# Kernel optimization log

Hardware: AMD Instinct MI355X
Metric: run time of the kernel (lower is better)

## Reference

```python
"""Hybrid streaming-encoder trunk.

DEPTH layers, each: RMSNorm -> one combined input projection whose columns are split among four
parallel token mixers (A: chunk-band attention with clipped relative-position bias, B: multi-head latent
attention with decoupled rotary key, C: forgetting attention, D: Conformer convolution module) ->
per-branch projection to D_MODEL -> per-channel sigmoid-gated sum -> output projection -> residual;
then RMSNorm -> squared-ReLU MLP -> residual. A final RMSNorm closes the trunk.

Inputs: x (BATCH, SEQ, D_MODEL) float32, positions (BATCH, SEQ) int32 (absolute stream positions, used
by the rotary key of mixer B), per-layer parameters stacked on a leading DEPTH axis.
Output: (BATCH, SEQ, D_MODEL).
"""
import jax, jax.numpy as jnp
from jax import lax
import numpy as np

D_MODEL = 1024
BATCH = 4
SEQ = 4096
DEPTH = 2

CHUNK = 64
Q_BLOCK = 128
HEAD_DIM = 64
NORM_EPS = 1e-6

A_HEADS = 4
A_W = A_HEADS * HEAD_DIM
A_LEFT_CHUNKS = 8
A_MAX_REL = 128

B_HEADS = 4
B_Q_LORA = 256
B_KV_LORA = 128
B_NOPE = 64
B_ROPE = 32
B_V = 64
ROPE_THETA = 10000.0

C_HEADS = 4
C_W = C_HEADS * HEAD_DIM
FORGET_BIAS_MEAN = 3.0

CONV_CH = 256
CONV_K = 31

N_BRANCH = 4
BRANCH_W = 256
D_FF = 4 * D_MODEL

IN_SPLITS = (A_W, A_W, A_W,
             B_Q_LORA, B_KV_LORA, B_ROPE,
             C_W, C_W, C_W, C_HEADS,
             CONV_CH, CONV_CH)
IN_COLS = sum(IN_SPLITS)


def _normal(key, shape, scale):
    return scale * jax.random.normal(key, shape, jnp.float32)


def rms_norm(x, g):
    xf = x.astype(jnp.float32)
    y = xf * lax.rsqrt(jnp.mean(xf * xf, axis=-1, keepdims=True) + NORM_EPS)
    return (y * g.astype(jnp.float32)).astype(x.dtype)


def layer_norm(x, g, b):
    xf = x.astype(jnp.float32)
    mu = jnp.mean(xf, axis=-1, keepdims=True)
    xc = xf - mu
    var = jnp.mean(xc * xc, axis=-1, keepdims=True)
    y = xc * lax.rsqrt(var + NORM_EPS) * g.astype(jnp.float32) + b.astype(jnp.float32)
    return y.astype(x.dtype)


def apply_rope(x, positions):
    half = x.shape[-1] // 2
    inv_freq = 1.0 / (ROPE_THETA ** (jnp.arange(half, dtype=jnp.float32) / half))
    ang = positions.astype(jnp.float32)[..., None] * inv_freq
    if x.ndim == 4:
        ang = ang[:, :, None, :]
    cos, sin = jnp.cos(ang), jnp.sin(ang)
    xf = x.astype(jnp.float32)
    x1, x2 = xf[..., :half], xf[..., half:]
    return jnp.concatenate([x1 * cos - x2 * sin, x2 * cos + x1 * sin], axis=-1).astype(x.dtype)


def chunk_band_attention(q, k, v, rel_table):
    """Each chunk of CHUNK queries attends to its own chunk and the A_LEFT_CHUNKS previous chunks.
    q, k, v: (B, S, H, D); rel_table: (H, 2*A_MAX_REL+1). Returns (B, S, H, D)."""
    b, s, h, d = q.shape
    nc = s // CHUNK
    w = A_LEFT_CHUNKS + 1
    qc = q.reshape(b, nc, CHUNK, h, d)

    def band(t):
        tc = t.reshape(b, nc, CHUNK, h, t.shape[-1])
        tp = jnp.pad(tc, ((0, 0), (A_LEFT_CHUNKS, 0), (0, 0), (0, 0), (0, 0)))
        return jnp.concatenate([tp[:, j:j + nc] for j in range(w)], axis=2)

    kb, vb = band(k), band(v)
    key_chunk = jnp.arange(nc)[:, None] + jnp.arange(w)[None, :] - A_LEFT_CHUNKS
    valid = jnp.repeat(key_chunk >= 0, CHUNK, axis=1)
    rel = (jnp.arange(CHUNK)[:, None] + A_LEFT_CHUNKS * CHUNK) - jnp.arange(w * CHUNK)[None, :]
    rel_idx = jnp.clip(rel, -A_MAX_REL, A_MAX_REL) + A_MAX_REL
    bias = rel_table[:, rel_idx].astype(jnp.float32)
    scores = jnp.einsum('bcqhd,bckhd->bchqk', qc, kb).astype(jnp.float32) * (d ** -0.5)
    scores = scores + bias[None, None]
    scores = jnp.where(valid[None, :, None, None, :], scores, -jnp.inf)
    p = jax.nn.softmax(scores, axis=-1).astype(v.dtype)
    out = jnp.einsum('bchqk,bckhd->bcqhd', p, vb)
    return out.reshape(b, s, h, -1)


def block_causal_attention(q, k, v, causal_unit, log_forget_cum=None):
    """Dense softmax attention swept in Q_BLOCK query blocks. Key s is visible to query t iff
    s // causal_unit <= t // causal_unit (causal_unit=CHUNK: chunk-causal, 1: per-frame causal).
    If log_forget_cum (B, S, H) is given, logits get F[t] - F[s] = sum_{s<j<=t} log f_j.
    q, k: (B, S, H, Dk); v: (B, S, H, Dv). Returns (B, S, H, Dv)."""
    b, s, h, dk = q.shape
    nb = s // Q_BLOCK
    scale = dk ** -0.5
    key_unit = jnp.arange(s) // causal_unit
    qb = q.reshape(b, nb, Q_BLOCK, h, dk).swapaxes(0, 1)
    starts = jnp.arange(nb) * Q_BLOCK

    def attend(q_blk, start, f_blk):
        sc = jnp.einsum('bqhd,bkhd->bhqk', q_blk, k).astype(jnp.float32) * scale
        if f_blk is not None:
            f_k = log_forget_cum.transpose(0, 2, 1)[:, :, None, :]
            sc = sc + f_blk.transpose(0, 2, 1)[..., None] - f_k
        q_unit = (start + jnp.arange(Q_BLOCK)) // causal_unit
        mask = key_unit[None, :] <= q_unit[:, None]
        sc = jnp.where(mask[None, None], sc, -jnp.inf)
        p = jax.nn.softmax(sc, axis=-1).astype(v.dtype)
        return jnp.einsum('bhqk,bkhd->bqhd', p, v)

    if log_forget_cum is None:
        out = lax.map(lambda xs: attend(xs[0], xs[1], None), (qb, starts))
    else:
        fb = log_forget_cum.reshape(b, nb, Q_BLOCK, h).swapaxes(0, 1)
        out = lax.map(lambda xs: attend(xs[0], xs[1], xs[2]), (qb, starts, fb))
    return out.swapaxes(0, 1).reshape(b, s, h, -1)


def hybrid_layer(x, positions, g_mix, w_in, w_gate, b_gate, rel_bias, g_q_lat, w_uq, g_kv_lat, w_ukv,
                 b_forget, w_dw, b_dw, g_conv_ln, b_conv_ln, w_branch, w_o, g_ffn, w_up, w_down):
    b, s, _ = x.shape
    h = rms_norm(x, g_mix)
    split_points = [int(i) for i in np.cumsum(IN_SPLITS)[:-1]]
    (a_q, a_k, a_v, b_qlat, b_kvlat, b_krope,
     c_q, c_k, c_v, c_f, d_val, d_gate) = jnp.split(h @ w_in, split_points, axis=-1)

    def heads(t, n):
        return t.reshape(b, s, n, -1)

    out_a = chunk_band_attention(heads(a_q, A_HEADS), heads(a_k, A_HEADS), heads(a_v, A_HEADS), rel_bias)

    q = (rms_norm(b_qlat, g_q_lat) @ w_uq).reshape(b, s, B_HEADS, B_NOPE + B_ROPE)
    q = jnp.concatenate([q[..., :B_NOPE], apply_rope(q[..., B_NOPE:], positions)], axis=-1)
    kv = (rms_norm(b_kvlat, g_kv_lat) @ w_ukv).reshape(b, s, B_HEADS, B_NOPE + B_V)
    k_rot = apply_rope(b_krope, positions)
    k = jnp.concatenate([kv[..., :B_NOPE],
                         jnp.broadcast_to(k_rot[:, :, None, :], (b, s, B_HEADS, B_ROPE))], axis=-1)
    out_b = block_causal_attention(q, k, kv[..., B_NOPE:], CHUNK)

    log_f = jax.nn.log_sigmoid(c_f.astype(jnp.float32) + b_forget.astype(jnp.float32))
    f_cum = jnp.cumsum(log_f, axis=1)
    out_c = block_causal_attention(heads(c_q, C_HEADS), heads(c_k, C_HEADS), heads(c_v, C_HEADS), 1, f_cum)

    u = d_val * jax.nn.sigmoid(d_gate)
    u = lax.conv_general_dilated(u, w_dw[:, None, :], window_strides=(1,), padding=[(CONV_K - 1, 0)],
                                 dimension_numbers=('NWC', 'WIO', 'NWC'),
                                 feature_group_count=CONV_CH) + b_dw
    out_d = jax.nn.silu(layer_norm(u, g_conv_ln, b_conv_ln))

    branches = jnp.stack([out_a.reshape(b, s, BRANCH_W), out_b.reshape(b, s, BRANCH_W),
                          out_c.reshape(b, s, BRANCH_W), out_d], axis=2)
    proj = jnp.einsum('bsnc,ncd->bsnd', branches, w_branch)
    gates = jax.nn.sigmoid(h @ w_gate + b_gate).reshape(b, s, N_BRANCH, D_MODEL)
    x = x + jnp.sum(gates * proj, axis=2) @ w_o

    hf = rms_norm(x, g_ffn)
    x = x + jnp.square(jax.nn.relu(hf @ w_up)) @ w_down
    return x


def setup_inputs(seed: int = 0) -> dict:
    key = jax.random.key(seed)
    ks = jax.random.split(key, 24)
    L = DEPTH
    x = _normal(ks[0], (BATCH, SEQ, D_MODEL), 1.0)
    offset = jax.random.randint(ks[1], (BATCH, 1), 0, 4 * SEQ, dtype=jnp.int32)
    positions = offset + jnp.arange(SEQ, dtype=jnp.int32)[None, :]
    return dict(
        x=x,
        positions=positions,
        g_mix=1.0 + _normal(ks[2], (L, D_MODEL), 0.05),
        w_in=_normal(ks[3], (L, D_MODEL, IN_COLS), D_MODEL ** -0.5),
        w_gate=_normal(ks[4], (L, D_MODEL, N_BRANCH * D_MODEL), D_MODEL ** -0.5),
        b_gate=_normal(ks[5], (L, N_BRANCH * D_MODEL), 0.02),
        rel_bias=_normal(ks[6], (L, A_HEADS, 2 * A_MAX_REL + 1), 0.2),
        g_q_lat=1.0 + _normal(ks[7], (L, B_Q_LORA), 0.05),
        w_uq=_normal(ks[8], (L, B_Q_LORA, B_HEADS * (B_NOPE + B_ROPE)), B_Q_LORA ** -0.5),
        g_kv_lat=1.0 + _normal(ks[9], (L, B_KV_LORA), 0.05),
        w_ukv=_normal(ks[10], (L, B_KV_LORA, B_HEADS * (B_NOPE + B_V)), B_KV_LORA ** -0.5),
        b_forget=FORGET_BIAS_MEAN + _normal(ks[11], (L, C_HEADS), 0.5),
        w_dw=_normal(ks[12], (L, CONV_K, CONV_CH), CONV_K ** -0.5),
        b_dw=_normal(ks[13], (L, CONV_CH), 0.02),
        g_conv_ln=1.0 + _normal(ks[14], (L, CONV_CH), 0.05),
        b_conv_ln=_normal(ks[15], (L, CONV_CH), 0.02),
        w_branch=_normal(ks[16], (L, N_BRANCH, BRANCH_W, D_MODEL), BRANCH_W ** -0.5),
        w_o=_normal(ks[17], (L, D_MODEL, D_MODEL), D_MODEL ** -0.5),
        g_ffn=1.0 + _normal(ks[18], (L, D_MODEL), 0.05),
        w_up=_normal(ks[19], (L, D_MODEL, D_FF), D_MODEL ** -0.5),
        w_down=_normal(ks[20], (L, D_FF, D_MODEL), D_FF ** -0.5),
        g_final=1.0 + _normal(ks[21], (D_MODEL,), 0.05),
    )


def reference(x, positions, g_mix, w_in, w_gate, b_gate, rel_bias, g_q_lat, w_uq, g_kv_lat, w_ukv,
              b_forget, w_dw, b_dw, g_conv_ln, b_conv_ln, w_branch, w_o, g_ffn, w_up, w_down, g_final):
    for l in range(DEPTH):
        x = hybrid_layer(x, positions, g_mix[l], w_in[l], w_gate[l], b_gate[l], rel_bias[l],
                         g_q_lat[l], w_uq[l], g_kv_lat[l], w_ukv[l], b_forget[l], w_dw[l], b_dw[l],
                         g_conv_ln[l], b_conv_ln[l], w_branch[l], w_o[l], g_ffn[l], w_up[l], w_down[l])
    return rms_norm(x, g_final)
```

## Files before the change

kernel.hip:

```cpp
#include <hip/hip_runtime.h>
#include <hip/hip_cooperative_groups.h>
#include <cstdio>
#include <cstdint>
namespace cg = cooperative_groups;

#define LAS __attribute__((address_space(3)))
typedef unsigned short bf16_t;
typedef short bf16x8 __attribute__((ext_vector_type(8)));
typedef short s16x4 __attribute__((ext_vector_type(4)));
typedef float f32x4 __attribute__((ext_vector_type(4)));
typedef float f32x16 __attribute__((ext_vector_type(16)));
typedef unsigned u32x4 __attribute__((ext_vector_type(4)));
typedef unsigned u32x2 __attribute__((ext_vector_type(2)));
typedef float f32x2_t __attribute__((ext_vector_type(2)));
typedef __bf16 bf16x2_t __attribute__((ext_vector_type(2)));

constexpr int NB = 4, SEQ = 4096, DM = 1024, TOK = NB * SEQ, DFF = 4096, INC = 2468, PLD = 2560;
constexpr int C_AQ = 0, C_AK = 256, C_AV = 512, C_BQL = 768, C_BKVL = 1024, C_BKR = 1152, C_CQ = 1184, C_CK = 1440, C_CV = 1696, C_CF = 1952, C_DV = 1956, C_DG = 2212;
constexpr float LOG2E = 1.4426950408889634f;
constexpr float EPS = 1e-6f;
constexpr size_t MiB = 1u << 20;
constexpr size_t WS_W1T = 4 * MiB, WS_W2T = 12 * MiB, WS_XN = 20 * MiB, WS_PROJ = 52 * MiB, WS_XA = 52 * MiB, WS_H = 116 * MiB;
constexpr size_t WS_QKVB = 132 * MiB, WS_MIXED = 132 * MiB, WS_BR = 164 * MiB, WS_LAT = 196 * MiB, WS_U = 208 * MiB;
constexpr size_t WS_WINT = 216 * MiB, WS_WGT = 221 * MiB, WS_WLT = 229 * MiB, WS_WBT = 230 * MiB, WS_WOT = 238 * MiB;
// ... 254 lines not shown
        }
    }
};

template <class Epi, class Sched>
__device__ __forceinline__ void gemm_phase(LAS unsigned char* lds, const int lda, const int ldb, const Sched& S, const Epi& E) {
    const int tid = fresh_tid(), wid = __builtin_amdgcn_readfirstlane(tid >> 6), lane = tid & 63, wr = wid >> 2, wc = wid & 3, fr = lane & 15, fq = lane >> 4;
    unsigned voffA[2], voffB[2];
#pragma unroll
    for (int i = 0; i < 2; ++i) { int R, C; stage_rc(tid * 16 + i * 8192, R, C); const int Rb = Epi::PERM ? ((R & ~31) + perm32(R & 31)) : R;
        voffA[i] = (unsigned)(R * lda + C) * 2u; voffB[i] = (unsigned)(Rb * ldb + C) * 2u; }
    const size_t kstep = (size_t)(BK * 2);
    const size_t hstepA = (size_t)HALF * lda * 2, hstepB = (size_t)HALF * ldb * 2;
    const unsigned ldsw = (unsigned)wid * 1024u;
    const int aoff = lds_byte(wr * 64 + fr, fq * 8), boff = lds_byte(wc * 32 + fr, fq * 8);
#define PG8_SA(b, h) (((b) * 2 + (h)) * HTB)
#define PG8_SB(b, h) ((4 + (b) * 2 + (h)) * HTB)
#define PG8_STAGE(bufoff, gbase, voff) do { _Pragma("unroll") for (int _i = 0; _i < 2; ++_i) \
        __builtin_amdgcn_global_load_lds((const unsigned*)((const char*)(gbase) + (voff)[_i]), (LAS unsigned*)(lds + (bufoff) + ldsw + _i * 8192), 16, 0, 0); } while (0)
#define PG8_LDA(dst, b, h) do { _Pragma("unroll") for (int m = 0; m < 4; ++m) _Pragma("unroll") for (int k = 0; k < 2; ++k) dst[m][k] = *(const LAS bf16x8*)(lds + PG8_SA(b, h) + aoff + m * 2048 + k * 1024); } while (0)
#define PG8_LDB(dst, b, h) do { _Pragma("unroll") for (int n = 0; n < 2; ++n) _Pragma("unroll") for (int k = 0; k < 2; ++k) dst[n][k] = *(const LAS bf16x8*)(lds + PG8_SB(b, h) + boff + n * 2048 + k * 1024); } while (0)
#define PG8_MMA(ai, bj, At, Bt) do { __builtin_amdgcn_s_setprio(1); _Pragma("unroll") for (int m = 0; m < 4; ++m) _Pragma("unroll") for (int n = 0; n < 2; ++n) _Pragma("unroll") for (int k = 0; k < 2; ++k) \
        acc[ai][bj][m][n] = __builtin_amdgcn_mfma_f32_16x16x32_bf16(Bt[n][k], At[m][k], acc[ai][bj][m][n], 0, 0, 0); __builtin_amdgcn_s_setprio(0); } while (0)
#define PG8_WAIT_V(n) asm volatile("s_waitcnt vmcnt(" #n ")" ::: "memory")
#define PG8_WAIT_L(n) asm volatile("s_waitcnt lgkmcnt(" #n ")" ::: "memory")
#define PG8_BAR __builtin_amdgcn_s_barrier()
#define PG8_SCHED __builtin_amdgcn_sched_barrier(0)
    Unit cur, nxt; int ui = 0;
    if (!S.next(0, cur)) return;
    f32x4 acc[2][2][4][2];
#pragma unroll
    for (int a = 0; a < 2; ++a)
#pragma unroll
        for (int b = 0; b < 2; ++b)
#pragma unroll
            for (int m = 0; m < 4; ++m)
#pragma unroll
                for (int n = 0; n < 2; ++n) acc[a][b][m][n] = (f32x4){0.f, 0.f, 0.f, 0.f};
    bf16x8 At[4][2], B0[2][2], B1[2][2];
    typename Epi::State est;
    const char* cA = cur.a; const char* cB = cur.b;
    PG8_STAGE(PG8_SB(0, 0), cB, voffB); PG8_STAGE(PG8_SB(0, 1), cB + hstepB, voffB); PG8_STAGE(PG8_SA(0, 0), cA, voffA); PG8_STAGE(PG8_SA(0, 1), cA + hstepA, voffA);
    if (wr == 1) PG8_BAR;
    PG8_WAIT_V(2); PG8_BAR;
    PG8_STAGE(PG8_SB(1, 0), cB + kstep, voffB); PG8_STAGE(PG8_SA(1, 0), cA + kstep, voffA); PG8_STAGE(PG8_SB(1, 1), cB + hstepB + kstep, voffB);
    PG8_WAIT_V(6); PG8_BAR;
    for (;;) {
        const bool has_next = S.next(ui + 1, nxt);
        const char* nA = has_next ? nxt.a : cA; const char* nB = has_next ? nxt.b : cB;
        const int nt = cur.nt;
        for (int t = 0; t < nt; t += 2) {
            const bool last = (t == nt - 2);
            const char* a1 = cA + (size_t)(t + 1) * kstep;
            const char* a2 = last ? nA : cA + (size_t)(t + 2) * kstep; const char* b2 = last ? nB : cB + (size_t)(t + 2) * kstep;
            const char* a3 = a2 + kstep; const char* b3 = b2 + kstep;
            PG8_LDB(B0, 0, 0); PG8_LDB(B1, 0, 1); PG8_SCHED; PG8_LDA(At, 0, 0); PG8_STAGE(PG8_SA(1, 1), a1 + hstepA, voffA);
            PG8_WAIT_V(8); PG8_WAIT_L(0); PG8_BAR; PG8_MMA(0, 0, At, B0); PG8_MMA(0, 1, At, B1); PG8_BAR; PG8_SCHED;
            PG8_LDA(At, 0, 1); PG8_STAGE(PG8_SB(0, 0), b2, voffB); PG8_STAGE(PG8_SB(0, 1), b2 + hstepB, voffB); PG8_STAGE(PG8_SA(0, 0), a2, voffA);
            PG8_WAIT_V(8); PG8_WAIT_L(0); PG8_BAR; PG8_MMA(1, 0, At, B0); PG8_MMA(1, 1, At, B1); PG8_BAR; PG8_SCHED;
            PG8_LDB(B0, 1, 0); PG8_LDB(B1, 1, 1); PG8_SCHED; PG8_LDA(At, 1, 0); PG8_STAGE(PG8_SA(0, 1), a2 + hstepA, voffA);
            PG8_WAIT_V(8); PG8_WAIT_L(0); PG8_BAR; PG8_MMA(0, 0, At, B0); PG8_MMA(0, 1, At, B1); PG8_BAR; PG8_SCHED;
            PG8_LDA(At, 1, 1); PG8_STAGE(PG8_SB(1, 0), b3, voffB); PG8_STAGE(PG8_SB(1, 1), b3 + hstepB, voffB); PG8_STAGE(PG8_SA(1, 0), a3, voffA);
            PG8_WAIT_V(8); PG8_WAIT_L(0); PG8_BAR; PG8_MMA(1, 0, At, B0); PG8_MMA(1, 1, At, B1); PG8_BAR; PG8_SCHED;
        }
        if (wr == 0) PG8_BAR;
        E(acc, est, cur, wr, wc, fr, fq);
        if (!has_next) break;
#pragma unroll
        for (int a = 0; a < 2; ++a)
#pragma unroll
            for (int b = 0; b < 2; ++b)
#pragma unroll
                for (int m = 0; m < 4; ++m)
#pragma unroll
                    for (int n = 0; n < 2; ++n) acc[a][b][m][n] = (f32x4){0.f, 0.f, 0.f, 0.f};
        cur = nxt; cA = nA; cB = nB; ++ui;
        if (wr == 1) PG8_BAR;
    }
    PG8_WAIT_V(0);
    PG8_BAR;
#undef PG8_SA
#undef PG8_SB
#undef PG8_STAGE
#undef PG8_LDA
#undef PG8_LDB
#undef PG8_MMA
#undef PG8_WAIT_V
#undef PG8_WAIT_L
#undef PG8_BAR
#undef PG8_SCHED
}
}

namespace att {
constexpr int VP = 144;
typedef short v4i16_t __attribute__((ext_vector_type(4)));
__device__ __forceinline__ int crow(int i, int h) { return (i & 3) + 8 * (i >> 2) + 4 * h; }
__device__ __forceinline__ s16x4 vtr(const LAS unsigned char* p) { return __builtin_bit_cast(s16x4, __builtin_amdgcn_ds_read_tr16_b64_v4i16((LAS v4i16_t*)p)); }
#define MFMA32(a, b, c) __builtin_amdgcn_mfma_f32_32x32x16_bf16((a), (b), (c), 0, 0, 0)

template <int MODE>
__device__ __forceinline__ void unit(int layer, int b, int h, int qb, LAS unsigned char* lds) {
    const cargs_t ap = get_args();
    unsigned char* const ws_ = ap->ws;
    constexpr int DK = MODE == 1 ? 96 : 64, ND = DK / 16, KP = DK * 2 + 16, KBUF = 64 * KP, VBUF = 64 * VP;
    LAS unsigned char* Ks = lds; LAS unsigned char* Vs = lds + 2 * KBUF;
    LAS float* Fs = (LAS float*)(lds + 2 * KBUF + 2 * VBUF); LAS float* Tab = Fs + 128;
    const int tid = fresh_tid(), lane = tid & 63, wid = __builtin_amdgcn_readfirstlane(tid >> 6), r = lane & 31, hh = lane >> 5;
    const size_t tok0 = (size_t)b * SEQ;
    const int qw = qb * 256 + wid * 32, qc = qw >> 6;
    const bf16_t* PROJ = (const bf16_t*)(ws_ + WS_PROJ); const bf16_t* QKVB = (const bf16_t*)(ws_ + WS_QKVB); const bf16_t* KROT = (const bf16_t*)(ws_ + WS_KROT);
    const float* FCUM = (const float*)(ws_ + WS_FCUM) + (size_t)(b * 4 + h) * SEQ;
    bf16_t* BR = (bf16_t*)(ws_ + WS_BR);
    const bf16_t *Qp, *Kp, *Vp; int ldq, ldk;
    if (MODE == 0) { Qp = PROJ + C_AQ + h * 64; Kp = PROJ + C_AK + h * 64; Vp = PROJ + C_AV + h * 64; ldq = PLD; ldk = PLD; }
    else if (MODE == 2) { Qp = PROJ + C_CQ + h * 64; Kp = PROJ + C_CK + h * 64; Vp = PROJ + C_CV + h * 64; ldq = PLD; ldk = PLD; }
    else { Qp = QKVB + h * 96; Kp = QKVB + 512 + h * 128; Vp = Kp + 64; ldq = 1024; ldk = 1024; }
    const int t_lo = (MODE == 0) ? (qb * 4 - 8 > 0 ? qb * 4 - 8 : 0) : 0, t_hi = qb * 4 + 4;
    const float cs = (MODE == 1 ? 0.10206207261596577f : 0.125f) * LOG2E;

    u32x4 kregA, vregA, kr2A, kregB, vregB, kr2B; float fregA = 0.f, fregB = 0.f;
    const int srow = tid >> 3, sch = tid & 7;
#define ATT_LOAD(j, X) do { const int jl_ = (j) < t_lo ? t_lo : (j); const size_t trow = tok0 + (size_t)jl_ * 64; \
        kreg##X = *(const u32x4*)(Kp + (trow + srow) * ldk + sch * 8); vreg##X = *(const u32x4*)(Vp + (trow + srow) * ldk + sch * 8); \
        if (MODE == 1) { kr2##X = *(const u32x4*)(KROT + (trow + ((tid >> 2) & 63)) * 32 + (tid & 3) * 8); } \
        if (MODE == 2) { freg##X = FCUM[jl_ * 64 + (tid & 63)]; } } while (0)
#define ATT_STORE(s, X) do { *(LAS u32x4*)(Ks + (s) * KBUF + srow * KP + sch * 16) = kreg##X; *(LAS u32x4*)(Vs + (s) * VBUF + srow * VP + sch * 16) = vreg##X; \
        if (MODE == 1) { if (tid < 256) *(LAS u32x4*)(Ks + (s) * KBUF + (tid >> 2) * KP + 128 + (tid & 3) * 16) = kr2##X; } \
        if (MODE == 2) { if (tid < 64) Fs[(s) * 64 + tid] = freg##X * LOG2E; } } while (0)

    ATT_LOAD(t_hi - 1, A);
    ATT_LOAD(t_hi - 2, B);
    if (MODE == 0) { if (tid < 257) Tab[tid] = ap->rel_bias[(size_t)(layer * 4 + h) * 257 + tid] * LOG2E; }
    bf16x8 qf[ND];
    { const bf16_t* qrow = Qp + (tok0 + qw + r) * ldq;
#pragma unroll
      for (int d0 = 0; d0 < ND; ++d0) qf[d0] = *(const bf16x8*)(qrow + d0 * 16 + hh * 8); }
    if (MODE == 1) {
        const float pos = (float)ap->pos[tok0 + qw + r];
#pragma unroll
        for (int j = 0; j < 8; ++j) {
            const float invf = exp2f(-(float)(8 * hh + j) * 0.8304820237218406f);
            const float ang = pos * invf, kk = rintf(ang * 0.15915494309189535f);
            float rem = fmaf(-kk, 6.2831854820251465f, ang); rem = fmaf(kk, 1.7484555e-7f, rem);
            const float sn = __sinf(rem), cn = __cosf(rem);
            const float x1 = bf2f((unsigned short)qf[4][j]), x2 = bf2f((unsigned short)qf[5][j]);
            const unsigned w = pk2(x1 * cn - x2 * sn, x2 * cn + x1 * sn);
            qf[4][j] = (short)(w & 0xffffu); qf[5][j] = (short)(w >> 16);
        }
    }
    float fq = 0.f;
    if (MODE == 2) fq = FCUM[qw + r] * LOG2E;
    float m_run = -INFINITY, l_run = 0.f;
    f32x16 o0, o1;
#pragma unroll
    for (int i = 0; i < 16; ++i) { o0[i] = 0.f; o1[i] = 0.f; }
    ATT_STORE(0, A);
    __syncthreads();
    const int i16 = lane & 15, vq = i16 >> 2, vp = i16 & 3, vblk = (lane >> 4) & 1;
    const int voff = (4 * hh + vq) * VP + vblk * 32 + vp * 8;

    auto compute = [&](const int j, const int s) __attribute__((always_inline)) {
        const bool active = (MODE == 0) ? (j <= qc && j >= qc - 8) : (j <= qc);
        if (active) {
            const LAS unsigned char* kb = Ks + s * KBUF + r * KP + hh * 16;
            f32x16 p0, p1;
#pragma unroll
            for (int i = 0; i < 16; ++i) { p0[i] = 0.f; p1[i] = 0.f; }
#pragma unroll
            for (int d0 = 0; d0 < ND; ++d0) {
                const bf16x8 kf0 = *(const LAS bf16x8*)(kb + d0 * 32), kf1 = *(const LAS bf16x8*)(kb + 32 * KP + d0 * 32);
                p0 = MFMA32(kf0, qf[d0], p0); p1 = MFMA32(kf1, qf[d0], p1);
            }
            if (MODE == 0) {
                const int delta = qc - j;
                if (delta >= 3) { const float cb = Tab[256];
#pragma unroll
                    for (int i = 0; i < 16; ++i) { p0[i] = fmaf(p0[i], cs, cb); p1[i] = fmaf(p1[i], cs, cb); }
                } else { const int brel = 64 * delta + (qw & 63) + r + 128;
#pragma unroll
                    for (int i = 0; i < 16; ++i) { const int kj = crow(i, hh); int i0 = brel - kj, i1 = brel - kj - 32;
                        i0 = i0 < 0 ? 0 : (i0 > 256 ? 256 : i0); i1 = i1 < 0 ? 0 : (i1 > 256 ? 256 : i1);
                        p0[i] = fmaf(p0[i], cs, Tab[i0]); p1[i] = fmaf(p1[i], cs, Tab[i1]); }
                }
            } else if (MODE == 1) {
#pragma unroll
                for (int i = 0; i < 16; ++i) { p0[i] *= cs; p1[i] *= cs; }
            } else {
                const LAS float* fs = Fs + s * 64 + 4 * hh;
#pragma unroll
                for (int g = 0; g < 4; ++g) { const f32x4 f0 = *(const LAS f32x4*)(fs + 8 * g), f1 = *(const LAS f32x4*)(fs + 32 + 8 * g);
#pragma unroll
                    for (int e = 0; e < 4; ++e) { p0[4 * g + e] = fmaf(p0[4 * g + e], cs, fq - f0[e]); p1[4 * g + e] = fmaf(p1[4 * g + e], cs, fq - f1[e]); } }
                if (j == qc) { const int qrel = (qw & 63) + r;
#pragma unroll
                    for (int i = 0; i < 16; ++i) { const int kj = crow(i, hh); if (kj > qrel) p0[i] = -INFINITY; if (kj + 32 > qrel) p1[i] = -INFINITY; } }
            }
            float mx = p0[0];
#pragma unroll
            for (int i = 1; i < 16; ++i) mx = fmaxf(mx, p0[i]);
#pragma unroll
            for (int i = 0; i < 16; ++i) mx = fmaxf(mx, p1[i]);
            { auto rr = __builtin_amdgcn_permlane32_swap(__float_as_uint(mx), __float_as_uint(mx), false, false); mx = fmaxf(__uint_as_float(rr[0]), __uint_as_float(rr[1])); }
            if (__all(mx < m_run - 40.f)) return;
            if (__any(mx > m_run)) {
                const float m_new = fmaxf(m_run, mx);
                const float alpha = __builtin_amdgcn_exp2f(m_run - m_new);
                m_run = m_new; l_run *= alpha;
#pragma unroll
                for (int i = 0; i < 16; ++i) { o0[i] *= alpha; o1[i] *= alpha; }
            }
            float sum = 0.f;
#pragma unroll
            for (int i = 0; i < 16; ++i) { p0[i] = __builtin_amdgcn_exp2f(p0[i] - m_run); p1[i] = __builtin_amdgcn_exp2f(p1[i] - m_run); sum += p0[i] + p1[i]; }
            l_run += sum;
            const LAS unsigned char* vb = Vs + s * VBUF + voff;
#pragma unroll
            for (int kbk = 0; kbk < 2; ++kbk)
#pragma unroll
                for (int st = 0; st < 2; ++st) {
                    const f32x16& pp = kbk ? p1 : p0;
                    u32x4 pw; pw.x = pk2(pp[8 * st + 0], pp[8 * st + 1]); pw.y = pk2(pp[8 * st + 2], pp[8 * st + 3]); pw.z = pk2(pp[8 * st + 4], pp[8 * st + 5]); pw.w = pk2(pp[8 * st + 6], pp[8 * st + 7]);
                    const bf16x8 pf = __builtin_bit_cast(bf16x8, pw);
                    const LAS unsigned char* vr = vb + (32 * kbk + 16 * st) * VP;
                    const s16x4 a_lo = vtr(vr), a_hi = vtr(vr + 8 * VP), b_lo = vtr(vr + 64), b_hi = vtr(vr + 8 * VP + 64);
                    const bf16x8 v0 = __builtin_shufflevector(a_lo, a_hi, 0, 1, 2, 3, 4, 5, 6, 7), v1 = __builtin_shufflevector(b_lo, b_hi, 0, 1, 2, 3, 4, 5, 6, 7);
                    o0 = MFMA32(v0, pf, o0); o1 = MFMA32(v1, pf, o1);
                }
        }
    };
    for (int j = t_hi - 1; j >= t_lo; j -= 2) {
        ATT_LOAD(j - 2, A);
        compute(j, 0);
        ATT_STORE(1, B);
        __syncthreads();
        ATT_LOAD(j - 3, B);
        compute(j - 1, 1);
        ATT_STORE(0, A);
        __syncthreads();
    }
    const float l_tot = l_run + __shfl_xor(l_run, 32);
    const float inv = 1.0f / l_tot;
    bf16_t* dst = BR + (tok0 + qw + r) * 1024 + (MODE == 0 ? 0 : (MODE == 1 ? 256 : 512)) + h * 64 + 4 * hh;
#pragma unroll
    for (int g = 0; g < 4; ++g) {
        u32x2 w0, w1;
        w0.x = pk2(o0[4 * g] * inv, o0[4 * g + 1] * inv); w0.y = pk2(o0[4 * g + 2] * inv, o0[4 * g + 3] * inv);
        w1.x = pk2(o1[4 * g] * inv, o1[4 * g + 1] * inv); w1.y = pk2(o1[4 * g + 2] * inv, o1[4 * g + 3] * inv);
        *(u32x2*)(dst + 8 * g) = w0; *(u32x2*)(dst + 32 + 8 * g) = w1;
    }
#undef ATT_LOAD
#undef ATT_STORE
}
}

__device__ __forceinline__ void transpose_item(const float* W, int N, int nblk, bf16_t* WT, int ldt, LAS float* scr, int item, int lane, const float* gk = nullptr) {
    const int kb = item / nblk, nb = item % nblk, k0 = 64 * kb, n0 = 32 * nb;
    const int nn = n0 + (lane & 31); const bool ok = nn < N;
    float tmp[32];
#pragma unroll
    for (int i = 0; i < 32; ++i) { const int kk = 2 * i + (lane >> 5); tmp[i] = ok ? W[(size_t)(k0 + kk) * N + nn] : 0.f; }
#pragma unroll
    for (int i = 0; i < 32; ++i) { const int kk = 2 * i + (lane >> 5); scr[kk * 33 + (lane & 31)] = tmp[i]; }
    LDS_WAIT(); asm volatile("" ::: "memory");
    const int c = lane & 7;
    f32x4 ga = {1.f, 1.f, 1.f, 1.f}, gb = ga;
    if (gk) { ga = *(const f32x4*)(gk + k0 + 8 * c); gb = *(const f32x4*)(gk + k0 + 8 * c + 4); }
#pragma unroll
    for (int j = 0; j < 4; ++j) { const int n = (lane >> 3) + 8 * j; const LAS float* s = scr + (8 * c) * 33 + n;
        u32x4 o; o.x = pk2(s[0 * 33] * ga.x, s[1 * 33] * ga.y); o.y = pk2(s[2 * 33] * ga.z, s[3 * 33] * ga.w); o.z = pk2(s[4 * 33] * gb.x, s[5 * 33] * gb.y); o.w = pk2(s[6 * 33] * gb.z, s[7 * 33] * gb.w);
        *(u32x4*)(WT + (size_t)(n0 + n) * ldt + k0 + 8 * c) = o; }
    LDS_WAIT(); asm volatile("" ::: "memory");
}
__device__ __forceinline__ void prenorm_row(const float* xrow, bf16_t* orow, float* rowss, int lane) {
    const f32x4* xr = (const f32x4*)xrow + lane;
    f32x4 v[4]; float s = 0.f;
#pragma unroll
    for (int j = 0; j < 4; ++j) { v[j] = xr[64 * j]; s += (v[j].x * v[j].x + v[j].y * v[j].y) + (v[j].z * v[j].z + v[j].w * v[j].w); }
    s = wave_sum(s); if (lane < 16) rowss[lane] = (lane == 0) ? s : 0.f;
#pragma unroll
    for (int j = 0; j < 4; ++j) { u32x2 w; w.x = pk2(v[j].x, v[j].y); w.y = pk2(v[j].z, v[j].w); ((u32x2*)orow)[lane + 64 * j] = w; }
}
__device__ __forceinline__ float logsig(float z) { return fminf(z, 0.f) - __logf(1.0f + __expf(-fabsf(z))); }


constexpr int I_G = 16 * 128, I_B = 4 * 32, I_O = 16 * 32, I_U = 16 * 128, I_D = 64 * 32, N_LATE_ITEMS = I_G + 4 * I_B + I_O + I_U + I_D;
__device__ __forceinline__ void late_weight_item(int l, int r, LAS float* scr, int lane) {
    const cargs_t ap = get_args(); unsigned char* const ws = ap->ws;
    if (r < I_G) { transpose_item(ap->w_gate + (size_t)l * 1024 * 4096, 4096, 128, (bf16_t*)(ws + WS_WGT), 1024, scr, r, lane, ap->g_mix + l * 1024); return; } r -= I_G;
    if (r < 4 * I_B) { const int n = r / I_B; transpose_item(ap->w_branch + (size_t)l * 4 * 256 * 1024 + (size_t)n * 256 * 1024, 1024, 32, (bf16_t*)(ws + WS_WBT) + (size_t)n * 1024 * 1024 + n * 256, 1024, scr, r % I_B, lane); return; } r -= 4 * I_B;
    if (r < I_O) { transpose_item(ap->w_o + (size_t)l * 1024 * 1024, 1024, 32, (bf16_t*)(ws + WS_WOT), 1024, scr, r, lane); return; } r -= I_O;
    if (r < I_U) { transpose_item(ap->w_up + (size_t)l * 1024 * 4096, 4096, 128, (bf16_t*)(ws + WS_W1T), 1024, scr, r, lane, ap->g_ffn + l * 1024); return; } r -= I_U;
    transpose_item(ap->w_down + (size_t)l * 4096 * 1024, 1024, 32, (bf16_t*)(ws + WS_W2T), 4096, scr, r, lane);
}
__device__ __forceinline__ void conv_tokens(int l, int t0, int lane) {
    const cargs_t ap = get_args(); unsigned char* const ws = ap->ws;
    const bf16_t* U = (const bf16_t*)(ws + WS_U); bf16_t* BR = (bf16_t*)(ws + WS_BR);
    const float* wdw = ap->w_dw + (size_t)l * 31 * 256; const f32x4 bdw = *(const f32x4*)(ap->b_dw + l * 256 + 4 * lane);
    const f32x4 gln = *(const f32x4*)(ap->g_conv_ln + l * 256 + 4 * lane), bln = *(const f32x4*)(ap->b_conv_ln + l * 256 + 4 * lane);
    const int ts0 = t0 & (SEQ - 1);
    const float* wl = wdw + 4 * lane; asm volatile("" : "+v"(wl));
    u32x2 ur[38];
#pragma unroll
    for (int i = 0; i < 38; ++i) { const int tt = ts0 - 30 + i; ur[i] = (u32x2){0u, 0u}; if (tt >= 0) ur[i] = *(const u32x2*)(U + (size_t)(t0 - 30 + i) * 256 + 4 * lane); }
    f32x4 acc[8];
#pragma unroll
    for (int j = 0; j < 8; ++j) acc[j] = bdw;
#pragma unroll
    for (int k = 0; k < 31; ++k) { const f32x4 w = *(const f32x4*)(wl + k * 256);
#pragma unroll
        for (int j = 0; j < 8; ++j) { const u32x2 u = ur[j + k];
            acc[j].x = fmaf(lo_f(u.x), w.x, acc[j].x); acc[j].y = fmaf(hi_f(u.x), w.y, acc[j].y); acc[j].z = fmaf(lo_f(u.y), w.z, acc[j].z); acc[j].w = fmaf(hi_f(u.y), w.w, acc[j].w); } }
#pragma unroll
    for (int j = 0; j < 8; ++j) {
        const float mean = wave_sum((acc[j].x + acc[j].y) + (acc[j].z + acc[j].w)) * (1.0f / 256.0f);
        const f32x4 d = acc[j] - mean;
        const float rstd = 1.0f / sqrtf(wave_sum((d.x * d.x + d.y * d.y) + (d.z * d.z + d.w * d.w)) * (1.0f / 256.0f) + EPS);
        const f32x4 y = d * rstd * gln + bln;
        u32x2 o; o.x = pk2(y.x * sigmoidf_(y.x), y.y * sigmoidf_(y.y)); o.y = pk2(y.z * sigmoidf_(y.z), y.w * sigmoidf_(y.w));
        *(u32x2*)(BR + (size_t)(t0 + j) * 1024 + 768 + 4 * lane) = o;
    }
}

__device__ __forceinline__ void win_item(int l, int r, LAS float* scr, int lane) {
    const cargs_t ap = get_args();
    transpose_item(ap->w_in + (size_t)l * 1024 * INC, INC, 80, (bf16_t*)(ap->ws + (l == 0 ? WS_WINT : WS_WINT1)), 1024, scr, r, lane, ap->g_mix + l * 1024);
}
__device__ __forceinline__ void wlat_chunk(int l, int c) {
    const cargs_t ap = get_args();
    const float* w_uq = ap->w_uq + (size_t)l * 256 * 384; const float* w_ukv = ap->w_ukv + (size_t)l * 128 * 512; const float* gq = ap->g_q_lat + l * 256; const float* gkv = ap->g_kv_lat + l * 128;
    const int n = c / 48, k0 = (c % 48) * 8; float v[8];
#pragma unroll
    for (int e = 0; e < 8; ++e) { const int k = k0 + e; v[e] = (n < 384 && k < 256) ? gq[k] * w_uq[(size_t)k * 384 + n] : ((n >= 512 && k >= 256) ? gkv[k - 256] * w_ukv[(size_t)(k - 256) * 512 + (n - 512)] : 0.f); }
    u32x4 o; o.x = pk2(v[0], v[1]); o.y = pk2(v[2], v[3]); o.z = pk2(v[4], v[5]); o.w = pk2(v[6], v[7]);
    *(u32x4*)((bf16_t*)(ap->ws + (l == 0 ? WS_WLT : WS_WLT1)) + (size_t)n * 384 + k0) = o;
}

#define XB_TMO      128
#define XB_XCNT(j)  (256  + 64 * (j))
#define XB_XSUB(j)  (1280 + 64 * (j))
#define XB_XGEN(j)  (2304 + 64 * (j))
#define XB_TOP      3328
#define XB_TOPGEN   3392
#define XCD_BAR_WORDS 3456
#define XB_SPIN_CAP (1u << 18)
__device__ __forceinline__ unsigned xb_ld(unsigned* p)              { return __hip_atomic_load(p, __ATOMIC_RELAXED, __HIP_MEMORY_SCOPE_AGENT); }
__device__ __forceinline__ unsigned xb_add(unsigned* p, unsigned v) { return __hip_atomic_fetch_add(p, v, __ATOMIC_RELAXED, __HIP_MEMORY_SCOPE_AGENT); }
__device__ __forceinline__ unsigned xb_xcc_id() { return (unsigned)__builtin_amdgcn_s_getreg((3 << 11) | 20) & 0xFu; }
#define XB_SPIN(cond, bar) do { unsigned _sp = 0; while (cond) { __builtin_amdgcn_s_sleep(1); \
    if ((++_sp & 255u) == 0u) { if (xb_ld(&(bar)[XB_TMO])) break; if (_sp > XB_SPIN_CAP) { atomicAdd(&(bar)[XB_TMO], 1u); break; } } } } while (0)
struct XcdBarrier { unsigned* bar; unsigned x; volatile LAS unsigned* st; };
__device__ __forceinline__ void xcd_barrier_complete(unsigned* bar, unsigned x, unsigned& nloc, unsigned& nx) {
    const unsigned G = gridDim.x * gridDim.y * gridDim.z;
    unsigned sum, cnt, mine, sp = 0u;
    for (;;) {
        sum = 0u; cnt = 0u; mine = 0u;
#pragma unroll
        for (unsigned j = 0; j < 16; ++j) { const unsigned c = xb_ld(&bar[XB_XCNT(j)]); sum += c; cnt += (c > 0u) ? 1u : 0u; mine = (j == x) ? c : mine; }
        if (sum == G) break;
        __builtin_amdgcn_s_sleep(1);
        if ((++sp & 255u) == 0u) { if (xb_ld(&bar[XB_TMO])) break; if (sp > XB_SPIN_CAP) { atomicAdd(&bar[XB_TMO], 1u); break; } }
    }
    nloc = mine > 0u ? mine : 1u; nx = cnt > 0u ? cnt : 1u;
}
__device__ __forceinline__ void xcd_barrier(const XcdBarrier& b) {
    asm volatile("s_waitcnt vmcnt(0)" ::: "memory");
    __syncthreads();
    if (threadIdx.x == 0) {
        unsigned* bar = b.bar;
        __builtin_amdgcn_s_waitcnt(0);
        unsigned nloc = b.st[0], nx = b.st[1];
        if (nloc == 0u) { xcd_barrier_complete(bar, b.x, nloc, nx); b.st[0] = nloc; b.st[1] = nx; }
        const unsigned old = xb_add(&bar[XB_XSUB(b.x)], 1u);
        const unsigned gen = old / nloc;
        if (old + 1u == (gen + 1u) * nloc) {
            __builtin_amdgcn_fence(__ATOMIC_RELEASE, "agent");
            asm volatile("s_waitcnt vmcnt(0)" ::: "memory");
            const unsigned og = xb_add(&bar[XB_TOP], 1u);
            const unsigned tg = og / nx;
            if (og + 1u == (tg + 1u) * nx) xb_add(&bar[XB_TOPGEN], 1u);
            else XB_SPIN(xb_ld(&bar[XB_TOPGEN]) == tg, bar);
            __builtin_amdgcn_fence(__ATOMIC_ACQUIRE, "agent");
            xb_add(&bar[XB_XGEN(b.x)], 1u);
            asm volatile("s_waitcnt vmcnt(0)" ::: "memory");
        } else {
            XB_SPIN(xb_ld(&bar[XB_XGEN(b.x)]) == gen, bar);
            __builtin_amdgcn_fence(__ATOMIC_ACQUIRE, "agent");
            asm volatile("s_waitcnt vmcnt(0)" ::: "memory");
        }
    }
    __syncthreads();
}
constexpr int CTL_BAR_WORD = 4096;
constexpr int LDS_MISC = 131072 + 128;
#define GRID_BAR() do { const cargs_t ap_ = get_args(); XcdBarrier b_; b_.bar = (unsigned*)(ap_->ws + WS_CTL) + CTL_BAR_WORD; b_.x = xb_xcc_id(); \
    b_.st = (volatile LAS unsigned*)(lds + LDS_MISC); xcd_barrier(b_); } while (0)

#define WSP(T, off) ((T*)(ws + (off)))
#define REP_P1 1
#define REP_P2 1
#define REP_P3 1
#define REP_P4 1
#define REP_P5 1
#define REP_P6 1
#define REP_P7 1
#define REP_P8 1
#define REP_P9 1
#define REP_P10 1
#define REP_SYNC 0
#define PHASE_BEGIN(R) _Pragma("unroll 1") for (int rep = 0; rep < (R); ++rep) {
#define PHASE_END GRID_BAR(); }
__global__ void __launch_bounds__(512, 2) fwd_megakernel(Args A_unused) {
    extern __shared__ __attribute__((aligned(16))) unsigned char lds_raw[];
    LAS unsigned char* lds = (LAS unsigned char*)lds_raw;
    {
        if (threadIdx.x < 8) ((LAS unsigned*)(lds + LDS_MISC))[threadIdx.x] = 0u;
        __syncthreads();
        const cargs_t ap = get_args();
        if (threadIdx.x == 0) (void)xb_add((unsigned*)(ap->ws + WS_CTL) + CTL_BAR_WORD + XB_XCNT(xb_xcc_id()), 1u);
    }
    cg::this_grid().sync();

#pragma unroll 1
    for (int l = 0; l < 2; ++l) {
        if (l == 0) {
        PHASE_BEGIN(REP_P1)
            const cargs_t ap = get_args(); unsigned char* const ws = ap->ws;
            const int tid = fresh_tid(), lane = tid & 63, wid = __builtin_amdgcn_readfirstlane(tid >> 6), G = gridDim.x, bx = blockIdx.x, gw = bx * 8 + wid, NGW = G * 8;
            LAS float* scr = (LAS float*)(lds + wid * 16384);
            for (int it = gw; it < 1280; it += NGW) win_item(0, it, scr, lane);
            for (int c = bx * 512 + tid; c < 1024 * 48; c += G * 512) wlat_chunk(0, c);
            const float* xin = ap->x; bf16_t* XN = WSP(bf16_t, WS_XN); float* rss = WSP(float, WS_ROWSS);
            for (int m = gw; m < TOK; m += NGW) prenorm_row(xin + (size_t)m * 1024, XN + (size_t)m * 1024, rss + (size_t)m * 16, lane);
        GRID_BAR(); }
        }
        PHASE_BEGIN(REP_P2)
            const cargs_t ap = get_args(); unsigned char* const ws = ap->ws;
            const char* hin = (l == 0) ? WSP(const char, WS_XN) : (const char*)ap->out;
            pg8::PlainOrder S{hin, (l == 0) ? WSP(const char, WS_WINT) : WSP(const char, WS_WINT1), 1024, 1024, 64, 10, 16, (int)gridDim.x, (int)blockIdx.x};
            const float* slots = WSP(const float, WS_ROWSS) + (size_t)(l * 2) * ROWSS_STRIDE;
            pg8::Unit u0; int pm0 = -1; if (S.next(0, u0)) { pm0 = u0.pm; fill_rinv_table(lds, slots, pm0); }
            pg8::EpiBf16<0, 1, true> E{WSP(bf16_t, WS_PROJ), PLD, slots, pm0, (unsigned)(uintptr_t)(lds + LDS_RINV), WSP(float, WS_LATSS)};
            pg8::gemm_phase(lds, 1024, 1024, S, E);
        PHASE_END
        PHASE_BEGIN(REP_P3)
            const cargs_t ap = get_args(); unsigned char* const ws = ap->ws;
            const int tid = fresh_tid(), lane = tid & 63, wid = __builtin_amdgcn_readfirstlane(tid >> 6), G = gridDim.x, bx = blockIdx.x, gw = bx * 8 + wid, NGW = G * 8;
            const bf16_t* PROJ = WSP(const bf16_t, WS_PROJ);
            if (bx < 16) {
                const int b = bx >> 2, h = bx & 3; const float bf = ap->b_forget[l * 4 + h];
                const bf16_t* src = PROJ + ((size_t)b * SEQ + tid * 8) * PLD + C_CF + h;
                float v[8];
#pragma unroll
                for (int i = 0; i < 8; ++i) v[i] = bf2f(src[(size_t)i * PLD]);
#pragma unroll
                for (int i = 0; i < 8; ++i) { v[i] = logsig(v[i] + bf); if (i) v[i] += v[i - 1]; }
                float incl = v[7];
#pragma unroll
                for (int o = 1; o < 64; o <<= 1) { const float u = __shfl_up(incl, o); if (lane >= o) incl += u; }
                LAS float* wtot = (LAS float*)(lds + 131072 + 64);
                if (lane == 63) wtot[wid] = incl;
                __syncthreads();
                float off = incl - v[7];
                for (int w = 0; w < wid; ++w) off += wtot[w];
                float* dst = WSP(float, WS_FCUM) + (size_t)(b * 4 + h) * SEQ + tid * 8;
                f32x4 o0 = {v[0] + off, v[1] + off, v[2] + off, v[3] + off}, o1 = {v[4] + off, v[5] + off, v[6] + off, v[7] + off};
                *(f32x4*)dst = o0; *(f32x4*)(dst + 4) = o1;
            }
            const int* posp = ap->pos;
            bf16_t* KROT = WSP(bf16_t, WS_KROT); bf16_t* U = WSP(bf16_t, WS_U);
            const float invf = exp2f(-(float)(lane & 15) * 0.8304820237218406f);
            for (int t0 = gw * 4; t0 < TOK; t0 += NGW * 4) {
                u32x2 dv4[4], dg4[4]; float x14[4], x24[4], pos4[4];
#pragma unroll
                for (int j = 0; j < 4; ++j) { const bf16_t* row = PROJ + (size_t)(t0 + j) * PLD;
                    dv4[j] = *(const u32x2*)(row + C_DV + 4 * lane); dg4[j] = *(const u32x2*)(row + C_DG + 4 * lane);
                    x14[j] = bf2f(row[C_BKR + (lane & 15)]); x24[j] = bf2f(row[C_BKR + 16 + (lane & 15)]); pos4[j] = (float)posp[t0 + j]; }
#pragma unroll
                for (int j = 0; j < 4; ++j) { const int t = t0 + j;
                    if (lane < 16) {
                        const float ang = pos4[j] * invf, kk = rintf(ang * 0.15915494309189535f);
                        float rem = fmaf(-kk, 6.2831854820251465f, ang); rem = fmaf(kk, 1.7484555e-7f, rem);
                        const float sn = __sinf(rem), cn = __cosf(rem);
                        const unsigned w = pk2(x14[j] * cn - x24[j] * sn, x24[j] * cn + x14[j] * sn);
                        KROT[(size_t)t * 32 + lane] = (bf16_t)(w & 0xffffu); KROT[(size_t)t * 32 + 16 + lane] = (bf16_t)(w >> 16);
                    }
                    {
                        const u32x2 v = dv4[j], gt = dg4[j];
                        u32x2 o; o.x = pk2(lo_f(v.x) * sigmoidf_(lo_f(gt.x)), hi_f(v.x) * sigmoidf_(hi_f(gt.x))); o.y = pk2(lo_f(v.y) * sigmoidf_(lo_f(gt.y)), hi_f(v.y) * sigmoidf_(hi_f(gt.y)));
                        *(u32x2*)(U + (size_t)t * 256 + 4 * lane) = o;
                    }
                }
            }
            { const cargs_t ap2 = get_args(); unsigned char* const ws = ap2->ws;
              pg8::PlainOrder S{WSP(const char, WS_PROJ) + C_BQL * 2, (l == 0) ? WSP(const char, WS_WLT) : WSP(const char, WS_WLT1), PLD, 384, 64, 4, 6, (int)gridDim.x, (int)blockIdx.x};
              pg8::EpiBf16<0, 2> E{WSP(bf16_t, WS_QKVB), 1024, nullptr, -1, 0u, WSP(float, WS_LATSS)};
              pg8::gemm_phase(lds, PLD, 384, S, E); }
        PHASE_END
        PHASE_BEGIN(REP_P5)
            LAS int* wq = (LAS int*)(lds + 131072);
            for (;;) {
                __syncthreads();
                if (threadIdx.x == 0) { const cargs_t ap = get_args(); wq[0] = atomicAdd((int*)(ap->ws + WS_CTL) + 16 * (l * 8 + rep), 1); }
                __syncthreads();
                const int it = wq[0];
                if (it >= 768 + 256 + N_LATE_ITEMS / 16 + (l == 0 ? 80 + 96 : 0)) break;
                if (it >= 768) {
                    const int tidq = fresh_tid(), laneq = tidq & 63, widq = __builtin_amdgcn_readfirstlane(tidq >> 6);
                    if (it < 1024) conv_tokens(l, ((it - 768) * 8 + widq) * 8, laneq);
                    else if (it >= 1024 + N_LATE_ITEMS / 16) {
                        const int e = it - (1024 + N_LATE_ITEMS / 16);
                        if (e < 80) { LAS float* scr = (LAS float*)(lds + widq * 16384); win_item(l + 1, e * 16 + widq * 2, scr, laneq); win_item(l + 1, e * 16 + widq * 2 + 1, scr, laneq); }
                        else wlat_chunk(l + 1, (e - 80) * 512 + tidq);
                    }
                    else { LAS float* scr = (LAS float*)(lds + widq * 16384); const int r0 = (it - 1024) * 16 + widq * 2; late_weight_item(l, r0, scr, laneq); late_weight_item(l, r0 + 1, scr, laneq); }
                    continue;
                }
                int mode, bh, qb;
                if (it >= 384 && it < 640) { const int a = it - 384; mode = 0; bh = a & 15; qb = a >> 4; }
                else { const int k = it < 384 ? it : it - 256; const int lvl = k >> 5, w = k & 31; qb = 15 - lvl; mode = (w < 16) ? 1 : 2; bh = w & 15; }
                if (mode == 0) att::unit<0>(l, bh >> 2, bh & 3, qb, lds);
                else if (mode == 1) att::unit<1>(l, bh >> 2, bh & 3, qb, lds);
                else att::unit<2>(l, bh >> 2, bh & 3, qb, lds);
            }
        PHASE_END
        PHASE_BEGIN(REP_P6)
            const cargs_t ap = get_args(); unsigned char* const ws = ap->ws;
            const char* hin = (l == 0) ? WSP(const char, WS_XN) : (const char*)ap->out;
            pg8::GateBranchOrder S{hin, WSP(const char, WS_BR), WSP(const char, WS_WGT), WSP(const char, WS_WBT), (int)gridDim.x, (int)blockIdx.x};
            const float* slots = WSP(const float, WS_ROWSS) + (size_t)(l * 2) * ROWSS_STRIDE; const float* bg = ap->b_gate + (size_t)l * 4096;
            pg8::Unit u0; int pm0 = -1, pd0 = -1;
            if (S.next(0, u0)) { pm0 = u0.pm; pd0 = u0.pn & 3; const int t = fresh_tid();
                ((LAS float*)(lds + LDS_BIAS))[t] = bg[(t >> 8) * 1024 + pd0 * 256 + (t & 255)]; ((LAS float*)(lds + LDS_BIAS))[t + 512] = bg[((t + 512) >> 8) * 1024 + pd0 * 256 + (t & 255)];
                fill_rinv_table(lds, slots, pm0); }
            pg8::EpiGateBranch E{WSP(bf16_t, WS_MIXED), bg, slots, (LAS unsigned*)(lds + 131072 + 1024), pm0, pd0, (unsigned)(uintptr_t)(lds + LDS_RINV), (unsigned)(uintptr_t)(lds + LDS_BIAS)};
            pg8::gemm_phase(lds, 1024, 1024, S, E);
        PHASE_END
        PHASE_BEGIN(REP_P7)
            const cargs_t ap = get_args(); unsigned char* const ws = ap->ws;
            pg8::PlainOrder S{WSP(const char, WS_MIXED), WSP(const char, WS_WOT), 1024, 1024, 64, 4, 16, (int)gridDim.x, (int)blockIdx.x};
            if (l == 0) { pg8::EpiRes<true> E{ap->x, WSP(bf16_t, WS_XA), WSP(float, WS_ROWSS) + (size_t)1 * ROWSS_STRIDE};
                pg8::gemm_phase(lds, 1024, 1024, S, E); }
            else { pg8::EpiRes<false> E{ap->out, WSP(bf16_t, WS_XA), WSP(float, WS_ROWSS) + (size_t)3 * ROWSS_STRIDE};
                pg8::gemm_phase(lds, 1024, 1024, S, E); }
        PHASE_END
        PHASE_BEGIN(REP_P9)
            const cargs_t ap = get_args(); unsigned char* const ws = ap->ws;
            pg8::PlainOrder S{WSP(const char, WS_XA), WSP(const char, WS_W1T), 1024, 1024, 64, 16, 16, (int)gridDim.x, (int)blockIdx.x};
            const float* slots = WSP(const float, WS_ROWSS) + (size_t)(l * 2 + 1) * ROWSS_STRIDE;
            pg8::Unit u0; int pm0 = -1; if (S.next(0, u0)) { pm0 = u0.pm; fill_rinv_table(lds, slots, pm0); }
            pg8::EpiBf16<2, 1> E{WSP(bf16_t, WS_H), 4096, slots, pm0, (unsigned)(uintptr_t)(lds + LDS_RINV), nullptr};
            pg8::gemm_phase(lds, 1024, 1024, S, E);
        PHASE_END
        PHASE_BEGIN(REP_P10)
            const cargs_t ap = get_args(); unsigned char* const ws = ap->ws;
            pg8::PlainOrder S{WSP(const char, WS_H), WSP(const char, WS_W2T), 4096, 4096, 64, 4, 64, (int)gridDim.x, (int)blockIdx.x};
            if (l == 0) { pg8::EpiRes<false> E{WSP(const bf16_t, WS_XA), (bf16_t*)ap->out, WSP(float, WS_ROWSS) + (size_t)2 * ROWSS_STRIDE};
                pg8::gemm_phase(lds, 4096, 4096, S, E); }
            else { pg8::EpiFinal E{WSP(const bf16_t, WS_XA), ap->out, WSP(float, WS_ROWSS) + (size_t)4 * ROWSS_STRIDE, ap->g_final, (unsigned*)(ws + WS_CTL) + 8192};
                pg8::gemm_phase(lds, 4096, 4096, S, E); }
        if (l == 0) GRID_BAR(); }
    }
    _Pragma("unroll 1") for (int i = 0; i < REP_SYNC; ++i) GRID_BAR();
}

extern "C" void kernel_launch(void* const* d_in, const int* in_sizes, int n_in, void* d_out, int out_size, void* d_ws, size_t ws_size, hipStream_t stream) {
    static int grid = 0;
    if (grid == 0) {
        if (n_in != 22 || out_size != TOK * DM || ws_size < WS_END) { fprintf(stderr, "kernel_launch: unexpected shapes (n_in %d out %d ws %zu)\n", n_in, out_size, ws_size); grid = -1; return; }
        int dev = 0, cus = 0, per_cu = 0;
        if (hipGetDevice(&dev) != hipSuccess || hipDeviceGetAttribute(&cus, hipDeviceAttributeMultiprocessorCount, dev) != hipSuccess) { grid = -1; return; }
        if (hipFuncSetAttribute((const void*)fwd_megakernel, hipFuncAttributeMaxDynamicSharedMemorySize, LDS_BYTES) != hipSuccess) { fprintf(stderr, "hipFuncSetAttribute failed\n"); grid = -1; return; }
        if (hipOccupancyMaxActiveBlocksPerMultiprocessor(&per_cu, (const void*)fwd_megakernel, 512, LDS_BYTES) != hipSuccess || per_cu < 1) { fprintf(stderr, "occupancy query: %d blocks per CU\n", per_cu); grid = -1; return; }
        grid = cus;
    }
    if (grid < 0) return;
    (void)hipMemsetAsync((char*)d_ws + WS_CTL, 0, 65536, stream);
    Args a{};
    a.x = (const float*)d_in[0]; a.pos = (const int*)d_in[1]; a.g_mix = (const float*)d_in[2]; a.w_in = (const float*)d_in[3]; a.w_gate = (const float*)d_in[4]; a.b_gate = (const float*)d_in[5];
    a.rel_bias = (const float*)d_in[6]; a.g_q_lat = (const float*)d_in[7]; a.w_uq = (const float*)d_in[8]; a.g_kv_lat = (const float*)d_in[9]; a.w_ukv = (const float*)d_in[10];
    a.b_forget = (const float*)d_in[11]; a.w_dw = (const float*)d_in[12]; a.b_dw = (const float*)d_in[13]; a.g_conv_ln = (const float*)d_in[14]; a.b_conv_ln = (const float*)d_in[15];
    a.w_branch = (const float*)d_in[16]; a.w_o = (const float*)d_in[17]; a.g_ffn = (const float*)d_in[18]; a.w_up = (const float*)d_in[19]; a.w_down = (const float*)d_in[20]; a.g_final = (const float*)d_in[21];
    a.out = (float*)d_out; a.ws = (unsigned char*)d_ws;
    void* args[] = {&a};
    hipError_t e = hipLaunchCooperativeKernel((const void*)fwd_megakernel, dim3(grid), dim3(512), args, LDS_BYTES, stream);
    if (e != hipSuccess) fprintf(stderr, "cooperative launch failed: %s (grid %d)\n", hipGetErrorString(e), grid);
}
```

Measured before the change: 1.525 ms.

## Early-exit forgetting attention when remaining chunks cannot contribute

The projection phase now computes a per-(batch,head) maximum squared key norm and publishes it with atomicMax. Mixer C's attention uses it with the query norm to bound the logits of the remaining key chunks. The waves vote through LDS and the block stops walking backward once the forget-gate decay makes further contributions negligible (more than 40 below the running max). This skips work on long causal histories. The costs are extra reductions, atomics and per-iteration votes, plus a dependence on a gridDim-based switch and on the max buffer being initialised correctly.

```diff
diff --git a/kernel.hip b/kernel.hip
--- a/kernel.hip
+++ b/kernel.hip
@@ -430,6 +430,17 @@
     float fq = 0.f;
     if (MODE == 2) fq = FCUM[qw + r] * LOG2E;
     float m_run = -INFINITY, l_run = 0.f;
+    float ub = 0.f; LAS int* wv = (LAS int*)(lds + 131072 + 768);
+    if (MODE == 2) {
+        float q2 = 0.f;
+#pragma unroll
+        for (int d0 = 0; d0 < 4; ++d0)
+#pragma unroll
+            for (int e = 0; e < 8; ++e) { const float x = bf2f((unsigned short)qf[d0][e]); q2 = fmaf(x, x, q2); }
+        { auto rr = __builtin_amdgcn_permlane32_swap(__float_as_uint(q2), __float_as_uint(q2), false, false); q2 = __uint_as_float(rr[0]) + __uint_as_float(rr[1]); }
+        const unsigned kbits = ((const unsigned*)(ws_ + WS_CTL))[1024 + b * 4 + h];
+        ub = sqrtf(q2) * sqrtf(__uint_as_float(kbits)) * cs * 1.0001f + 0.01f;
+    }
     f32x16 o0, o1;
 #pragma unroll
     for (int i = 0; i < 16; ++i) { o0[i] = 0.f; o1[i] = 0.f; }
@@ -510,12 +521,22 @@
     for (int j = t_hi - 1; j >= t_lo; j -= 2) {
         ATT_LOAD(j - 2, A);
         compute(j, 0);
+        if (MODE == 2) { const int vote = (j <= qc) ? (int)__all(ub + fq - Fs[0] < m_run - 40.f) : 0; if (lane == 0) wv[wid] = vote; }
         ATT_STORE(1, B);
         __syncthreads();
+        if (MODE == 2) { int all = 1;
+#pragma unroll
+            for (int w = 0; w < 8; ++w) all &= wv[w];
+            if (all) break; }
         ATT_LOAD(j - 3, B);
         compute(j - 1, 1);
+        if (MODE == 2) { const int vote = (j - 1 <= qc) ? (int)__all(ub + fq - Fs[64] < m_run - 40.f) : 0; if (lane == 0) wv[8 + wid] = vote; }
         ATT_STORE(0, A);
         __syncthreads();
+        if (MODE == 2) { int all = 1;
+#pragma unroll
+            for (int w = 0; w < 8; ++w) all &= wv[8 + w];
+            if (all) break; }
     }
     const float l_tot = l_run + __shfl_xor(l_run, 32);
     const float inv = 1.0f / l_tot;
@@ -748,11 +769,13 @@
             const int* posp = ap->pos;
             bf16_t* KROT = WSP(bf16_t, WS_KROT); bf16_t* U = WSP(bf16_t, WS_U);
             const float invf = exp2f(-(float)(lane & 15) * 0.8304820237218406f);
+            const bool kx = (gridDim.x == 256); unsigned* KMAXp = (unsigned*)(ws + WS_CTL) + 1024; LAS float* kred = (LAS float*)(lds + 131072 + 512); int kiter = 0;
+            if (!kx && bx == 0 && tid < 16) atomicMax(KMAXp + tid, 0x7f7fffffu);
             for (int t0 = gw * 4; t0 < TOK; t0 += NGW * 4) {
-                u32x2 dv4[4], dg4[4]; float x14[4], x24[4], pos4[4];
+                u32x2 dv4[4], dg4[4], ck4[4]; float x14[4], x24[4], pos4[4];
 #pragma unroll
                 for (int j = 0; j < 4; ++j) { const bf16_t* row = PROJ + (size_t)(t0 + j) * PLD;
-                    dv4[j] = *(const u32x2*)(row + C_DV + 4 * lane); dg4[j] = *(const u32x2*)(row + C_DG + 4 * lane);
+                    dv4[j] = *(const u32x2*)(row + C_DV + 4 * lane); dg4[j] = *(const u32x2*)(row + C_DG + 4 * lane); ck4[j] = *(const u32x2*)(row + C_CK + 4 * lane);
                     x14[j] = bf2f(row[C_BKR + (lane & 15)]); x24[j] = bf2f(row[C_BKR + 16 + (lane & 15)]); pos4[j] = (float)posp[t0 + j]; }
 #pragma unroll
                 for (int j = 0; j < 4; ++j) { const int t = t0 + j;
@@ -768,6 +791,19 @@
                         u32x2 o; o.x = pk2(lo_f(v.x) * sigmoidf_(lo_f(gt.x)), hi_f(v.x) * sigmoidf_(hi_f(gt.x))); o.y = pk2(lo_f(v.y) * sigmoidf_(lo_f(gt.y)), hi_f(v.y) * sigmoidf_(hi_f(gt.y)));
                         *(u32x2*)(U + (size_t)t * 256 + 4 * lane) = o;
                     }
+                }
+                if (kx) {
+                    float km = 0.f;
+#pragma unroll
+                    for (int j = 0; j < 4; ++j) { const float a0 = lo_f(ck4[j].x), a1 = hi_f(ck4[j].x), a2 = lo_f(ck4[j].y), a3 = hi_f(ck4[j].y); float q = (a0 * a0 + a1 * a1) + (a2 * a2 + a3 * a3);
+                        q += __shfl_xor(q, 1); q += __shfl_xor(q, 2); q += __shfl_xor(q, 4); q += __shfl_xor(q, 8); km = fmaxf(km, q); }
+                    const int par = kiter & 1; ++kiter;
+                    if ((lane & 15) == 0) kred[par * 32 + wid * 4 + (lane >> 4)] = km;
+                    __syncthreads();
+                    if (tid < 4) { float m = kred[par * 32 + tid];
+#pragma unroll
+                        for (int w = 1; w < 8; ++w) m = fmaxf(m, kred[par * 32 + w * 4 + tid]);
+                        atomicMax(KMAXp + (t0 >> 12) * 4 + tid, __float_as_uint(m)); }
                 }
             }
             { const cargs_t ap2 = get_args(); unsigned char* const ws = ap2->ws;
```

Result: no change. 1.508 ms (-1.1%).
